# Kernel optimization log

Measured on AMD Instinct MI355X. Metric: run time of the kernel, lower is better.

Reference implementation:

```python
import jax
import jax.numpy as jnp
from jax import lax
import numpy as np

D_MODEL = 1024
BATCH = 4
SEQ = 4096
DEPTH = 2

CTX_LEN = 256
GRID_W = 64
ROPE_BASE = 10000.0
EPS = 1e-6
HALF = 0.5
N_MOD = 9
D_FF = 2816

A_HEADS = 4
A_DK = 32
A_DV = 64
A_CHUNK = 64
B_HEADS = 6
B_Q_RANK = 256
B_KV_RANK = 128
B_NOPE = 64
B_ROPE = 32
B_DV = 64
B_DQK = B_NOPE + B_ROPE
B_SCALE = B_DQK ** -0.5
DENSE_QBLOCK = 128
C_HEADS = 6
C_KV_HEADS = 2
C_GROUP = C_HEADS // C_KV_HEADS
C_DH = 64
C_SCALE = C_DH ** -0.5
WINDOW = 128
C_BLOCK = 128

IN_SIZES = (A_HEADS * A_DK, A_HEADS * A_DK, A_HEADS * A_DV, A_HEADS * A_DV, 4 * A_HEADS,
            B_Q_RANK, B_KV_RANK, B_ROPE,
            C_HEADS * C_DH, C_KV_HEADS * C_DH, C_KV_HEADS * C_DH)
D_IN = sum(IN_SIZES)
MIX_WIDTH = A_HEADS * A_DV + B_HEADS * B_DV + C_HEADS * C_DH


def rms_norm(x, g):
    xf = x.astype(jnp.float32)
    y = xf * lax.rsqrt(jnp.mean(xf * xf, axis=-1, keepdims=True) + EPS)
    return (y * g.astype(jnp.float32)).astype(x.dtype)


def modulate(h, g, shift, scale):
    return rms_norm(h, g) * (1 + scale) + shift


def swiglu(h, wi, wo):
    gt, up = jnp.split(h @ wi, 2, axis=-1)
    return (jax.nn.silu(gt) * up) @ wo


def rope_1d(x, pos):
    half = x.shape[-1] // 2
    inv = ROPE_BASE ** (-jnp.arange(half, dtype=jnp.float32) / half)
    ang = pos.astype(jnp.float32)[:, None] * inv
    cos = jnp.cos(ang)[:, None, :]
    sin = jnp.sin(ang)[:, None, :]
    xf = x.astype(jnp.float32)
    x1, x2 = xf[..., :half], xf[..., half:]
    return jnp.concatenate([x1 * cos - x2 * sin, x1 * sin + x2 * cos], axis=-1).astype(x.dtype)


def rope_2d(x, row, col):
    r = x.shape[-1] // 2
    return jnp.concatenate([rope_1d(x[..., :r], row), rope_1d(x[..., r:], col)], axis=-1)


def split_cols(p):
    return jnp.split(p, [int(i) for i in np.cumsum(IN_SIZES)[:-1]], axis=-1)


def mlstm_chunked(q, k, v, ig, lf, state):
    B, H, T, DK = q.shape
    L = A_CHUNK
    NC = T // L

    def to_chunks(a):
        return jnp.moveaxis(a.reshape((B, H, NC, L) + a.shape[3:]), 2, 0)

    mask = jnp.tril(jnp.ones((L, L), dtype=bool))

    def step(carry, inp):
        C, n, m = carry
        qq, kk, vv, ii, ff = inp
        b = jnp.cumsum(ff, axis=-1)
        dlog = jnp.where(mask, b[..., :, None] - b[..., None, :] + ii[..., None, :], -jnp.inf)
        inter = b + m[..., None]
        m_t = jnp.maximum(inter, jnp.max(dlog, axis=-1))
        w = jnp.exp(dlog - m_t[..., None])
        a_inter = jnp.exp(inter - m_t)
        s = jnp.einsum('bhtd,bhsd->bhts', qq, kk) * w
        num = a_inter[..., None] * jnp.einsum('bhtd,bhde->bhte', qq, C) + jnp.einsum('bhts,bhse->bhte', s, vv)
        den = a_inter * jnp.einsum('bhtd,bhd->bht', qq, n) + jnp.sum(s, axis=-1)
        h = num / jnp.maximum(jnp.abs(den), jnp.exp(-m_t))[..., None]
        b_last = b[..., -1]
        g = b_last[..., None] - b + ii
        m_new = jnp.maximum(b_last + m, jnp.max(g, axis=-1))
        decay = jnp.exp(b_last + m - m_new)
        wg = jnp.exp(g - m_new[..., None])
        C_new = decay[..., None, None] * C + jnp.einsum('bhs,bhsd,bhse->bhde', wg, kk, vv)
        n_new = decay[..., None] * n + jnp.einsum('bhs,bhsd->bhd', wg, kk)
        return (C_new, n_new, m_new), h

    state, hs = lax.scan(step, state, tuple(to_chunks(a) for a in (q, k, v, ig, lf)))
    h = jnp.moveaxis(hs, 0, 2).reshape(B, H, T, v.shape[-1])
    return h, state


def mlstm_branch(parts_l, parts_c, gate_b, out_norm, need_ctx):
    def prep(q, k, v, g):
        B, T, _ = q.shape

        def hd(a, d):
            return a.reshape(B, T, A_HEADS, d).transpose(0, 2, 1, 3).astype(jnp.float32)

        g = (g.astype(jnp.float32) + gate_b.astype(jnp.float32)).reshape(B, T, 4, A_HEADS).transpose(2, 0, 3, 1)
        return (hd(q, A_DK) * A_DK ** -0.5, hd(k, A_DK), hd(v, A_DV),
                g[0], jax.nn.log_sigmoid(g[1]), g[2], jax.nn.log_sigmoid(g[3]))

    def rev(a):
        return jnp.flip(a, axis=2)

    def both(q, k, v, ig_f, lf_f, ig_b, lf_b, st_f, st_b):
        h_f, st_f = mlstm_chunked(q, k, v, ig_f, lf_f, st_f)
        h_b, st_b = mlstm_chunked(rev(q), rev(k), rev(v), rev(ig_b), rev(lf_b), st_b)
        return h_f + rev(h_b), st_f, st_b

    def finish(h, o):
        B, _, T, _ = h.shape
        h = rms_norm(h.transpose(0, 2, 1, 3), out_norm.reshape(A_HEADS, A_DV))
        return (jax.nn.sigmoid(o.astype(jnp.float32)) * h.reshape(B, T, A_HEADS * A_DV)).astype(o.dtype)

    in_c = prep(parts_c[0], parts_c[1], parts_c[2], parts_c[4])
    in_l = prep(parts_l[0], parts_l[1], parts_l[2], parts_l[4])
    B = in_c[0].shape[0]
    zero = (jnp.zeros((B, A_HEADS, A_DK, A_DV), jnp.float32),
            jnp.zeros((B, A_HEADS, A_DK), jnp.float32),
            jnp.zeros((B, A_HEADS), jnp.float32))
    h_c, st_f, st_b = both(*in_c, zero, zero)
    h_l, _, _ = both(*in_l, st_f, st_b)
    y_l = finish(h_l, parts_l[3])
    y_c = finish(h_c, parts_c[3]) if need_ctx else None
    return y_l, y_c


def dense_attend(q, k, v, scale):
    s = jnp.einsum('bhqd,bhkd->bhqk', q, k).astype(jnp.float32) * scale
    p = jax.nn.softmax(s, axis=-1)
    return jnp.einsum('bhqk,bhkd->bhqd', p.astype(v.dtype), v)


def mla_branch(parts_l, parts_c, cq_norm, ckv_norm, w_uq, w_ukv, q_norm, k_norm, row, col, need_ctx):
    def heads(cq, ckv, kr, rotate):
        B, T, _ = cq.shape
        q = (rms_norm(cq, cq_norm) @ w_uq).reshape(B, T, B_HEADS, B_DQK)
        kv = (rms_norm(ckv, ckv_norm) @ w_ukv).reshape(B, T, B_HEADS, B_NOPE + B_DV)
        k = jnp.concatenate([kv[..., :B_NOPE], jnp.broadcast_to(kr[:, :, None, :], (B, T, B_HEADS, B_ROPE))], axis=-1)
        v = kv[..., B_NOPE:]
        q = rms_norm(q, q_norm)
        k = rms_norm(k, k_norm)
        if rotate:
            q = jnp.concatenate([q[..., :B_NOPE], rope_2d(q[..., B_NOPE:], row, col)], axis=-1)
            k = jnp.concatenate([k[..., :B_NOPE], rope_2d(k[..., B_NOPE:], row, col)], axis=-1)
        return q.transpose(0, 2, 1, 3), k.transpose(0, 2, 1, 3), v.transpose(0, 2, 1, 3)

    q_l, k_l, v_l = heads(parts_l[0], parts_l[1], parts_l[2], True)
    q_c, k_c, v_c = heads(parts_c[0], parts_c[1], parts_c[2], False)
    B, H, T, _ = q_l.shape
    k_all = jnp.concatenate([k_c, k_l], axis=2)
    v_all = jnp.concatenate([v_c, v_l], axis=2)
    nq = T // DENSE_QBLOCK
    qb = q_l.reshape(B, H, nq, DENSE_QBLOCK, B_DQK).transpose(2, 0, 1, 3, 4)
    ob = lax.map(lambda qq: dense_attend(qq, k_all, v_all, B_SCALE), qb)
    y_l = ob.transpose(1, 0, 3, 2, 4).reshape(B, T, H * B_DV)
    y_c = None
    if need_ctx:
        y_c = dense_attend(q_c, k_c, v_c, B_SCALE).transpose(0, 2, 1, 3).reshape(B, q_c.shape[2], H * B_DV)
    return y_l, y_c


def gqa_branch(parts_l, parts_c, q_norm, k_norm, sink, row, col, need_ctx):
    def heads(q, k, v, rotate):
        B, T, _ = q.shape
        q = rms_norm(q.reshape(B, T, C_HEADS, C_DH), q_norm)
        k = rms_norm(k.reshape(B, T, C_KV_HEADS, C_DH), k_norm)
        v = v.reshape(B, T, C_KV_HEADS, C_DH)
        if rotate:
            q = rope_2d(q, row, col)
            k = rope_2d(k, row, col)
        q = q.reshape(B, T, C_KV_HEADS, C_GROUP, C_DH).transpose(0, 2, 3, 1, 4)
        return q, k.transpose(0, 2, 1, 3), v.transpose(0, 2, 1, 3)

    q_l, k_l, v_l = heads(parts_l[0], parts_l[1], parts_l[2], True)
    q_c, k_c, v_c = heads(parts_c[0], parts_c[1], parts_c[2], False)
    B, KVH, G, T, dh = q_l.shape
    n_ctx = k_c.shape[2]
    nb = T // C_BLOCK
    sink_h = sink.astype(jnp.float32).reshape(C_KV_HEADS, C_GROUP)

    def band(a):
        ap = jnp.pad(a, ((0, 0), (0, 0), (C_BLOCK, C_BLOCK), (0, 0))).reshape(B, KVH, nb + 2, C_BLOCK, dh)
        return jnp.concatenate([ap[:, :, :-2], ap[:, :, 1:-1], ap[:, :, 2:]], axis=3)

    kb, vb = band(k_l), band(v_l)
    qb = q_l.reshape(B, KVH, G, nb, C_BLOCK, dh)
    s_band = jnp.einsum('bkgnqd,bknsd->bkgnqs', qb, kb).astype(jnp.float32) * C_SCALE
    blk = jnp.arange(nb)[:, None, None] * C_BLOCK
    qpos = blk + jnp.arange(C_BLOCK)[None, :, None]
    kpos = blk - C_BLOCK + jnp.arange(3 * C_BLOCK)[None, None, :]
    valid = (jnp.abs(qpos - kpos) <= WINDOW) & (kpos >= 0) & (kpos < T)
    s_band = jnp.where(valid, s_band, -jnp.inf)
    s_ctx = jnp.einsum('bkgnqd,bkcd->bkgnqc', qb, k_c).astype(jnp.float32) * C_SCALE
    s_sink = jnp.broadcast_to(sink_h[None, :, :, None, None, None], s_ctx.shape[:-1] + (1,))
    p = jax.nn.softmax(jnp.concatenate([s_sink, s_ctx, s_band], axis=-1), axis=-1)
    o = (jnp.einsum('bkgnqc,bkcd->bkgnqd', p[..., 1:1 + n_ctx].astype(v_c.dtype), v_c)
         + jnp.einsum('bkgnqs,bknsd->bkgnqd', p[..., 1 + n_ctx:].astype(vb.dtype), vb))
    y_l = o.reshape(B, KVH, G, T, dh).transpose(0, 3, 1, 2, 4).reshape(B, T, C_HEADS * C_DH)
    y_c = None
    if need_ctx:
        s = jnp.einsum('bkgtd,bkcd->bkgtc', q_c, k_c).astype(jnp.float32) * C_SCALE
        s0 = jnp.broadcast_to(sink_h[None, :, :, None, None], s.shape[:-1] + (1,))
        pc = jax.nn.softmax(jnp.concatenate([s0, s], axis=-1), axis=-1)[..., 1:]
        oc = jnp.einsum('bkgtc,bkcd->bkgtd', pc.astype(v_c.dtype), v_c)
        y_c = oc.transpose(0, 3, 1, 2, 4).reshape(B, n_ctx, C_HEADS * C_DH)
    return y_l, y_c


def token_mix(h_l, h_c, w_in, mlstm_gate_b, mlstm_out_norm, mla_cq_norm, mla_ckv_norm, mla_w_uq, mla_w_ukv,
              mla_q_norm, mla_k_norm, gqa_q_norm, gqa_k_norm, gqa_sink, row, col, need_ctx):
    p_l = split_cols(h_l @ w_in)
    p_c = split_cols(h_c @ w_in)
    ya_l, ya_c = mlstm_branch(p_l[0:5], p_c[0:5], mlstm_gate_b, mlstm_out_norm, need_ctx)
    yb_l, yb_c = mla_branch(p_l[5:8], p_c[5:8], mla_cq_norm, mla_ckv_norm, mla_w_uq, mla_w_ukv,
                            mla_q_norm, mla_k_norm, row, col, need_ctx)
    yc_l, yc_c = gqa_branch(p_l[8:11], p_c[8:11], gqa_q_norm, gqa_k_norm, gqa_sink, row, col, need_ctx)
    y_l = jnp.concatenate([ya_l, yb_l, yc_l], axis=-1)
    y_c = jnp.concatenate([ya_c, yb_c, yc_c], axis=-1) if need_ctx else None
# ... rest of the reference not shown
```

## Files before the change

### kernel.hip

```cpp
#include <hip/hip_runtime.h>
#include <cstdio>
#include <cstdint>
#define MK_N_LAUNCHES 1
namespace pg8 {
#define PG8_LAS __attribute__((address_space(3)))
typedef unsigned short bf16_t;
typedef short bf16x8 __attribute__((ext_vector_type(8)));
typedef float f32x4 __attribute__((ext_vector_type(4)));
typedef unsigned u32x4 __attribute__((ext_vector_type(4)));
constexpr int BM = 256, BK = 64, HALF = 128, HTB = HALF * BK * 2  , STAGE_BYTES = 8 * HTB, NXCD = 8, WGM = 8;

__host__ __device__ __forceinline__ int lds_byte(int r, int c) { const int st = (r >> 4) * 2 + (c >> 5), rr = r & 15, cc = c & 31, ob = rr * 64 + cc * 2; return st * 1024 + (ob ^ (((ob >> 9) & 1) << 5)); }
__host__ __device__ __forceinline__ void stage_rc(int b, int& R, int& C) { const int st = b / 1024, sb = b % 1024, swz = sb ^ (((sb >> 9) & 1) << 5); R = (st >> 1) * 16 + swz / 64; C = (st & 1) * 32 + (swz % 64) / 2; }
__host__ __device__ __forceinline__ int perm32(int rho) { const int n = rho >> 4, i = rho & 15; return 8 * (i >> 2) + 4 * n + (i & 3); }

struct Unit { int pm, pn, kt0, nt, half; };
struct Gemm { const bf16_t* A; const bf16_t* Bt; int M, N, K; };

struct StaticOrder {
    int nM, nN, nwg, G, c, ntK;
    __host__ __device__ void init(int M, int N, int G_, int c_, int K_) { nM = M / BM; nN = N / BM; nwg = nM * nN; G = G_; c = c_; ntK = K_ / BK; }
    __host__ __device__ bool next(int i, Unit& u) const {
        const long L = (long)i * G + c; if (L >= nwg) return false;
        int wgid = (int)L; { const int q = nwg / NXCD, r = nwg % NXCD, xcd = wgid % NXCD, off = wgid / NXCD; wgid = (xcd < r ? xcd * (q + 1) : r * (q + 1) + (xcd - r) * q) + off; }
        const int nig = WGM * nN, gid = wgid / nig, fm = gid * WGM, gsz = (nM - fm) < WGM ? (nM - fm) : WGM;
        u.pm = fm + ((wgid % nig) % gsz); u.pn = (wgid % nig) / gsz; u.kt0 = 0; u.nt = ntK; u.half = 0; return true;
    }
    __device__ __forceinline__ void a_ready(const Unit&) const {}
    __device__ __forceinline__ void done(const Unit&) const {}
};

struct SplitOrder {
    StaticOrder lat; int NS, ntS;
    __host__ __device__ void init(int N, int K, int G_, int c_, int NS_) { lat.init(16384, N, G_, c_, K); NS = NS_; ntS = NS_ ? (K / BK) / NS_ : 0; }
    __host__ __device__ bool next(int i, Unit& u) const {
        if (lat.G == lat.nwg && i < 2 && lat.c < 16 * NS) i = 1 - i;
        const long L = (long)i * lat.G + lat.c; if (L < lat.nwg) return lat.next(i, u);
        const int idx = (int)(L - lat.nwg); if (idx >= 16 * NS) return false;
        const int tile = idx / NS, sl = idx % NS; u.pm = 64 + (tile >> 2); u.pn = tile & 3; u.kt0 = sl * ntS; u.nt = ntS; u.half = 0; return true;
    }
    __device__ __forceinline__ void a_ready(const Unit&) const {}
    __device__ __forceinline__ void done(const Unit&) const {}
};

struct InprojOrder {
    StaticOrder full7; int G, c;
    __host__ __device__ void init(int G_, int c_, int K) { full7.init(17408, 7 * 256, G_, c_, K); G = G_; c = c_; }
    __host__ __device__ bool next(int i, Unit& u) const {
        if (G != 256) { if (i > 0) return false; u.pm = 0; u.pn = 0; u.kt0 = 0; u.nt = full7.ntK; u.half = 0; return c == 0; }
        if (i == 0 || (i == 1 && c < 220)) { const bool ok = full7.next(i, u); if (ok && u.pn >= 3) u.pn += 1; return ok; }
        int hidx;
        if (i == 1) hidx = c - 220;
        else if (i == 2 && c >= 220 && c < 252) hidx = 36 + (c - 220);
        else return false;
        u.pm = hidx; u.pn = 3; u.kt0 = 0; u.nt = full7.ntK; u.half = 1; return true;
    }
    __device__ __forceinline__ void a_ready(const Unit&) const {}
    __device__ __forceinline__ void done(const Unit&) const {}
};

struct UpOrder {
    int G, c;
// ... 419 lines not shown
            const f32x4* sh4 = (const f32x4*)modp(F_MOD, l, s, 3 * which); const f32x4* sc4 = (const f32x4*)modp(F_MOD, l, s, 3 * which + 1);
            f32x4 gs[4], sh[4];
#pragma unroll
            for (int j = 0; j < 4; ++j) { const f32x4 g = g4[lane + 64 * j], sc = sc4[lane + 64 * j]; sh[j] = sh4[lane + 64 * j]; gs[j] = g * (sc + 1.f); }
            float ss = 0.f;
#pragma unroll
            for (int j = 0; j < 4; ++j) ss += cur[j].x * cur[j].x + cur[j].y * cur[j].y + cur[j].z * cur[j].z + cur[j].w * cur[j].w;
            ss = wave_sum(ss);
            const float rstd = rsqrtf(ss * (1.f / D) + EPS);
            uint2* o = (uint2*)(F_XN + (size_t)m * D);
#pragma unroll
            for (int j = 0; j < 4; ++j) { const f32x4 y = cur[j] * rstd * gs[j] + sh[j]; uint2 r; r.x = pk2(y.x, y.y); r.y = pk2(y.z, y.w); o[lane + 64 * j] = r; }
#pragma unroll
            for (int j = 0; j < 4; ++j) cur[j] = nxt[j];
        }
    }
    if (Mrows > ML) {
        LAS float* xs = (LAS float*)(F.lds);
        for (int r0 = F.vcu * 4; r0 < MC; r0 += F.G * 4) {
            const int row = r0 + (F.wave >> 1), hf = F.wave & 1;
            f32x4* xr = (f32x4*)(F_XBC + (size_t)row * D) + hf * 128;
            f32x4 v[2];
#pragma unroll
            for (int j = 0; j < 2; ++j) v[j] = xr[lane + 64 * j];
            if (npend > 0) {
                f32x4 t[11][2];
#pragma unroll
                for (int s = 0; s < 11; ++s) { const int sc_ = s < npend ? s : npend - 1; const f32x4* sr = (const f32x4*)(slab + ((size_t)sc_ * MC + row) * D) + hf * 128;
#pragma unroll
                    for (int j = 0; j < 2; ++j) t[s][j] = sr[lane + 64 * j]; }
                f32x4 a[2] = {{0.f, 0.f, 0.f, 0.f}, {0.f, 0.f, 0.f, 0.f}};
#pragma unroll
                for (int s = 0; s < 11; ++s) { const float w = s < npend ? 1.f : 0.f;
#pragma unroll
                    for (int j = 0; j < 2; ++j) a[j] += t[s][j] * w; }
#pragma unroll
                for (int j = 0; j < 2; ++j) { v[j] += ((const f32x4*)pgate)[hf * 128 + lane + 64 * j] * pcoef * a[j]; xr[lane + 64 * j] = v[j]; }
            }
            float ss = 0.f;
#pragma unroll
            for (int j = 0; j < 2; ++j) ss += v[j].x * v[j].x + v[j].y * v[j].y + v[j].z * v[j].z + v[j].w * v[j].w;
            ss = wave_sum(ss);
            __syncthreads();
            if (lane == 0) xs[F.wave] = ss;
            __syncthreads();
            ss = xs[F.wave] + xs[F.wave ^ 1];
            const float rstd = rsqrtf(ss * (1.f / D) + EPS);
            const f32x4* sh4 = (const f32x4*)modp(F_MOD, l, 4, 3 * which) + hf * 128; const f32x4* sc4 = (const f32x4*)modp(F_MOD, l, 4, 3 * which + 1) + hf * 128;
            uint2* o = (uint2*)(F_XN + (size_t)(ML + row) * D) + hf * 128;
#pragma unroll
            for (int j = 0; j < 2; ++j) {
                f32x4 g = g4[hf * 128 + lane + 64 * j], sh = sh4[lane + 64 * j], sc = sc4[lane + 64 * j];
                uint2 r; r.x = pk2(v[j].x * rstd * g.x * (1.f + sc.x) + sh.x, v[j].y * rstd * g.y * (1.f + sc.y) + sh.y);
                r.y = pk2(v[j].z * rstd * g.z * (1.f + sc.z) + sh.z, v[j].w * rstd * g.w * (1.f + sc.w) + sh.w);
                o[lane + 64 * j] = r;
            }
        }
    }
}
__device__ __forceinline__ f32x4 ld_bf4(const bf16_t* p) { uint2 w = *(const uint2*)p; f32x4 r; r.x = __uint_as_float(w.x << 16); r.y = __uint_as_float(w.x & 0xffff0000u); r.z = __uint_as_float(w.y << 16); r.w = __uint_as_float(w.y & 0xffff0000u); return r; }
__device__ __forceinline__ f32x4 cvt_bf4(uint2 w) { f32x4 r; r.x = __uint_as_float(w.x << 16); r.y = __uint_as_float(w.x & 0xffff0000u); r.z = __uint_as_float(w.y << 16); r.w = __uint_as_float(w.y & 0xffff0000u); return r; }
__device__ __forceinline__ void st_bf4(bf16_t* p, float a, float b, float c, float d) { uint2 r; r.x = pk2(a, b); r.y = pk2(c, d); *(uint2*)p = r; }

__device__ __forceinline__ void rope64(float (&v)[4], int l16, int prow, int pcolp) {
    int d0 = 4 * l16; int pos = d0 < 32 ? prow : pcolp; int dd0 = d0 & 31; bool first = dd0 < 16;
#pragma unroll
    for (int i = 0; i < 4; ++i) {
        float other = xchg4(v[i], l16);
        int fi = (dd0 & 15) + i;
        float inv = exp2f(-(float)fi * (13.287712379549449f / 16.f));
        float s, c; sincos_b((float)pos * inv, s, c);
        v[i] = first ? (v[i] * c - other * s) : (other * s + v[i] * c);
    }
}
__device__ __forceinline__ void rope32(float (&v)[4], int l8, int prow, int pcolp) {
    int rd0 = 4 * l8; int pos = rd0 < 16 ? prow : pcolp; int r16 = rd0 & 15; bool first = r16 < 8;
#pragma unroll
    for (int i = 0; i < 4; ++i) {
        float other = xchg2(v[i]);
        int fi = (r16 & 7) + i;
        float inv = exp2f(-(float)fi * (13.287712379549449f / 8.f));
        float s, c; sincos_b((float)pos * inv, s, c);
        v[i] = first ? (v[i] * c - other * s) : (other * s + v[i] * c);
    }
}
__device__ __forceinline__ void ph_prepA(Frame& F, int l) {
    OPAQUE_TID(F);
    const int gw = F.vcu * 8 + F.wave, NGW = F.G * 8, lane = F.lane, l16 = lane & 15;
    const float* cq_norm = F.in[I_CQN] + l * 256; const float* ckv_norm = F.in[I_CKVN] + l * 128; const float* gq_norm = F.in[I_GQN] + l * 64; const float* gk_norm = F.in[I_GKN] + l * 64;
    uint2 nraw[4];
    { const bf16_t* pr = F_P16B + (size_t)(gw < M ? gw : 0) * 1024 + 4 * lane;
#pragma unroll
      for (int j = 0; j < 4; ++j) nraw[j] = *(const uint2*)(pr + 256 * j); }
    for (int m = gw; m < M; m += NGW) {
        RowInfo ri = rowinfo(m); const bool lat = !ri.isctx; const int prow = ri.t >> 6, pcl = ri.t & 63;
        const f32x4 v0 = cvt_bf4(nraw[0]), v1 = cvt_bf4(nraw[1]), v2 = cvt_bf4(nraw[2]), v3 = cvt_bf4(nraw[3]);
        { const int mn = m + NGW < M ? m + NGW : m; const bf16_t* pr = F_P16B + (size_t)mn * 1024 + 4 * lane;
#pragma unroll
          for (int j = 0; j < 4; ++j) nraw[j] = *(const uint2*)(pr + 256 * j); }
        { float ss = wave_sum(v0.x * v0.x + v0.y * v0.y + v0.z * v0.z + v0.w * v0.w); float rstd = rsqrtf(ss * (1.f / 256.f) + EPS);
          f32x4 g = ((const f32x4*)cq_norm)[lane]; st_bf4(F_CKN + (size_t)m * 384 + 4 * lane, v0.x * rstd * g.x, v0.y * rstd * g.y, v0.z * rstd * g.z, v0.w * rstd * g.w); }
        { float p = lane < 32 ? (v1.x * v1.x + v1.y * v1.y + v1.z * v1.z + v1.w * v1.w) : 0.f; float ss = wave_sum(p); float rstd = rsqrtf(ss * (1.f / 128.f) + EPS);
          if (lane < 32) { f32x4 g = ((const f32x4*)ckv_norm)[lane]; st_bf4(F_CKN + (size_t)m * 384 + 256 + 4 * lane, v1.x * rstd * g.x, v1.y * rstd * g.y, v1.z * rstd * g.z, v1.w * rstd * g.w); } }
#pragma unroll
        for (int part = 0; part < 2; ++part) {
            f32x4 x = part ? v2 : v1; const bool ok = part ? true : lane >= 32; const int hq = part ? 2 + (lane >> 4) : ((lane >> 4) & 1);
            float ss = x.x * x.x + x.y * x.y + x.z * x.z + x.w * x.w;
            ss = sum16(ss);
            float rstd = rsqrtf(ss * (1.f / 64.f) + EPS); f32x4 g = ((const f32x4*)gq_norm)[l16];
            float v[4] = {x.x * rstd * g.x, x.y * rstd * g.y, x.z * rstd * g.z, x.w * rstd * g.w};
            float vr[4] = {v[0], v[1], v[2], v[3]}; rope64(vr, l16, prow, pcl);
            if (lat) { v[0] = vr[0]; v[1] = vr[1]; v[2] = vr[2]; v[3] = vr[3]; }
            constexpr float QSC = 0.125f * 1.4426950408889634f;
            if (ok) st_bf4(F_QC + (((size_t)ri.b * 6 + hq) * TS + ri.sp) * 64 + 4 * l16, v[0] * QSC, v[1] * QSC, v[2] * QSC, v[3] * QSC);
        }
        { const int kvh = (lane & 31) >> 4; const bool isk = lane < 32; f32x4 x = v3;
          float ss = x.x * x.x + x.y * x.y + x.z * x.z + x.w * x.w;
          ss = sum16(ss);
          float rstd = rsqrtf(ss * (1.f / 64.f) + EPS); f32x4 g = ((const f32x4*)gk_norm)[l16];
          float v[4] = {x.x * rstd * g.x, x.y * rstd * g.y, x.z * rstd * g.z, x.w * rstd * g.w};
          float vr[4] = {v[0], v[1], v[2], v[3]}; rope64(vr, l16, prow, pcl);
          if (lat) { v[0] = vr[0]; v[1] = vr[1]; v[2] = vr[2]; v[3] = vr[3]; }
          const size_t off = (((size_t)ri.b * 2 + kvh) * TS + ri.sp) * 64 + 4 * l16;
          if (isk) st_bf4(F_KC + off, v[0], v[1], v[2], v[3]); else st_bf4(F_VC + off, x.x, x.y, x.z, x.w); }
    }
}
__device__ __forceinline__ void ph_prepB(Frame& F, int l) {
    OPAQUE_TID(F);
    const int gw = ((F.vcu + F.G / 2) % F.G) * 8 + F.wave, NGW = F.G * 8, lane = F.lane, l32 = lane & 31, d0 = 4 * l32;
    const float* q_norm = F.in[I_MQN] + l * 96; const float* k_norm = F.in[I_MKN] + l * 96;
    f32x4 nkr; uint2 nq[3], nkv[3];
    { const int m0 = gw < M ? gw : 0; nkr = *(const f32x4*)(F_G32 + (size_t)m0 * 64 + 16 + 4 * (lane & 7));
#pragma unroll
      for (int j = 0; j < 3; ++j) { nq[j] = *(const uint2*)(F_QUP + (size_t)m0 * 768 + 256 * j + 4 * lane); nkv[j] = *(const uint2*)(F_KVUP + (size_t)m0 * 768 + 256 * j + 4 * lane); } }
    for (int m = gw; m < M; m += NGW) {
        RowInfo ri = rowinfo(m); const bool lat = !ri.isctx; const int prow = ri.t >> 6, pcl = ri.t & 63;
        f32x4 kr = nkr; if (lane >= 8) kr = (f32x4){0.f, 0.f, 0.f, 0.f};
        uint2 qraw[3], kvraw[3];
#pragma unroll
        for (int j = 0; j < 3; ++j) { qraw[j] = nq[j]; kvraw[j] = nkv[j]; }
        { const int mn = m + NGW < M ? m + NGW : m; nkr = *(const f32x4*)(F_G32 + (size_t)mn * 64 + 16 + 4 * (lane & 7));
#pragma unroll
          for (int j = 0; j < 3; ++j) { nq[j] = *(const uint2*)(F_QUP + (size_t)mn * 768 + 256 * j + 4 * lane); nkv[j] = *(const uint2*)(F_KVUP + (size_t)mn * 768 + 256 * j + 4 * lane); } }
        float krr[4];
        { f32x4 gk = ((const f32x4*)k_norm)[16 + (lane & 7)]; float kv_[4] = {kr.x * gk.x, kr.y * gk.y, kr.z * gk.z, kr.w * gk.w}; float kvr_[4] = {kv_[0], kv_[1], kv_[2], kv_[3]};
          rope32(kvr_, lane & 7, prow, pcl);
#pragma unroll
          for (int i = 0; i < 4; ++i) krr[i] = lat ? kvr_[i] : kv_[i]; }
        float sskr = kr.x * kr.x + kr.y * kr.y + kr.z * kr.z + kr.w * kr.w; sskr = __int_as_float(__builtin_amdgcn_readfirstlane(__float_as_int(sum16(sskr))));
#pragma unroll
        for (int j = 0; j < 3; ++j) {
            const int h = 2 * j + (lane >> 5);
            { f32x4 xq = cvt_bf4(qraw[j]);
              float x[4] = {xq.x, xq.y, xq.z, xq.w}; if (d0 >= 96) { x[0] = x[1] = x[2] = x[3] = 0.f; }
              float ss = x[0] * x[0] + x[1] * x[1] + x[2] * x[2] + x[3] * x[3];
              ss = sum32(ss);
              float rstd = rsqrtf(ss * (1.f / 96.f) + EPS);
              f32x4 g = {0.f, 0.f, 0.f, 0.f}; if (d0 < 96) g = ((const f32x4*)q_norm)[l32];
              float v[4] = {x[0] * rstd * g.x, x[1] * rstd * g.y, x[2] * rstd * g.z, x[3] * rstd * g.w};
              float vr[4] = {v[0], v[1], v[2], v[3]};
              rope32(vr, (l32 - 16) & 7, prow, pcl);
              if (lat && l32 >= 16 && l32 < 24) { v[0] = vr[0]; v[1] = vr[1]; v[2] = vr[2]; v[3] = vr[3]; }
              constexpr float QSB = 0.10206207261596575f * 1.4426950408889634f;
              if (d0 < 96) st_bf4(F_QB + (((size_t)ri.b * 6 + h) * TS + ri.sp) * 96 + d0, v[0] * QSB, v[1] * QSB, v[2] * QSB, v[3] * QSB); }
            { f32x4 xk = cvt_bf4(kvraw[j]);
              float x[4] = {xk.x, xk.y, xk.z, xk.w};
              float ss = d0 < 64 ? (x[0] * x[0] + x[1] * x[1] + x[2] * x[2] + x[3] * x[3]) : 0.f;
              ss = sum32(ss);
              float rstd = rsqrtf((ss + sskr) * (1.f / 96.f) + EPS);
              const size_t kbase = (((size_t)ri.b * 6 + h) * TS + ri.sp) * 96;
              if (d0 < 64) { f32x4 g = ((const f32x4*)k_norm)[l32]; st_bf4(F_KB + kbase + d0, x[0] * rstd * g.x, x[1] * rstd * g.y, x[2] * rstd * g.z, x[3] * rstd * g.w); }
              else { *(uint2*)(F_VB + (((size_t)ri.b * 6 + h) * TS + ri.sp) * 64 + (d0 - 64)) = kvraw[j]; }
#pragma unroll
              for (int hh = 0; hh < 2; ++hh) {
                  const float rs = __int_as_float(hh ? __builtin_amdgcn_readlane(__float_as_int(rstd), 32) : __builtin_amdgcn_readlane(__float_as_int(rstd), 0));
                  if (lane < 8) st_bf4(F_KB + (((size_t)ri.b * 6 + 2 * j + hh) * TS + ri.sp) * 96 + 64 + 4 * lane, krr[0] * rs, krr[1] * rs, krr[2] * rs, krr[3] * rs);
              } }
        }
    }
}
using pg8::Unit;
__device__ __forceinline__ float swg(float g, float u) { return (g * u) * __builtin_amdgcn_rcpf(1.f + __builtin_amdgcn_exp2f(-g)); }
struct EpiSwiglu { static constexpr bool PERM = true, AFTER_DRAIN = false; bf16_t* hid;
    __device__ __forceinline__ void operator()(const pg8::f32x4 (&acc)[2][2][4][2], const Unit& u, int wr, int wc, int fr_, int fq_) const {
        int fr = fr_, fq = fq_; asm volatile("" : "+v"(fr), "+v"(fq));
#ifdef PROBE_EPI2
        for (int rep_ = 0; rep_ < 2; ++rep_) { asm volatile("" ::: "memory");
#endif
        const int row0 = u.pm * 256 + wr * 64 + fr, hc = u.pn * 128 + wc * 32 + 8 * fq;
#pragma unroll
        for (int ai = 0; ai < 2; ++ai)
#pragma unroll
            for (int m = 0; m < 4; ++m) { const pg8::f32x4 g0 = acc[ai][0][m][0], g1 = acc[ai][0][m][1], u0 = acc[ai][1][m][0], u1 = acc[ai][1][m][1];
                u32x4 w; w.x = pg8::cvt_pk_bf16(swg(g0[0], u0[0]), swg(g0[1], u0[1])); w.y = pg8::cvt_pk_bf16(swg(g0[2], u0[2]), swg(g0[3], u0[3]));
                w.z = pg8::cvt_pk_bf16(swg(g1[0], u1[0]), swg(g1[1], u1[1])); w.w = pg8::cvt_pk_bf16(swg(g1[2], u1[2]), swg(g1[3], u1[3]));
                *(u32x4*)(hid + (size_t)(row0 + ai * 128 + m * 16) * DFF + hc) = w; }
#ifdef PROBE_EPI2
        }
#endif
    }
};
struct EpiResid { static constexpr bool PERM = false, AFTER_DRAIN = false; const float* baseL; float* outL; float* slab; const float* modl  ; int gate; float coef;
    __device__ __forceinline__ void operator()(const pg8::f32x4 (&acc)[2][2][4][2], const Unit& u, int wr, int wc, int fr_, int fq_) const {
        int fr = fr_, fq = fq_; asm volatile("" : "+v"(fr), "+v"(fq));
        const int col0 = u.pn * 256 + wc * 32 + 4 * fq;
        if (u.pm >= ML / 256) {
            float* sp = slab + ((size_t)(u.kt0 / u.nt) * MC + (u.pm * 256 - ML) + wr * 64 + fr) * D + col0;
#pragma unroll
            for (int ai = 0; ai < 2; ++ai)
#pragma unroll
                for (int m = 0; m < 4; ++m)
#pragma unroll
                    for (int bj = 0; bj < 2; ++bj)
#pragma unroll
                        for (int n = 0; n < 2; ++n) *(pg8::f32x4*)(sp + (size_t)(ai * 128 + m * 16) * D + bj * 128 + n * 16) = acc[ai][bj][m][n];
            return;
        }
        const int s = u.pm / (T / 256); const int rb = u.pm * 256 + wr * 64 + fr;
        const float* gp = modl + ((size_t)s * 9 + gate) * D;
        pg8::f32x4 gv[2][2];
#pragma unroll
        for (int bj = 0; bj < 2; ++bj)
#pragma unroll
            for (int n = 0; n < 2; ++n) gv[bj][n] = *(const pg8::f32x4*)(gp + col0 + bj * 128 + n * 16) * coef;
#ifdef PROBE_EPIR2
#pragma unroll 1
        for (int rep_ = 0; rep_ < 2; ++rep_) { asm volatile("" ::: "memory"); const float cz = rep_ ? 1.f : 0.f; const float* baseL = rep_ ? this->outL : this->baseL;
#pragma unroll
        for (int ai = 0; ai < 2; ++ai)
#pragma unroll
            for (int m = 0; m < 4; ++m) { const size_t off = (size_t)(rb + ai * 128 + m * 16) * D + col0;
#pragma unroll
                for (int bj = 0; bj < 2; ++bj)
#pragma unroll
                    for (int n = 0; n < 2; ++n) { const pg8::f32x4 bs = *(const pg8::f32x4*)(baseL + off + bj * 128 + n * 16); *(pg8::f32x4*)(outL + off + bj * 128 + n * 16) = bs + gv[bj][n] * cz * acc[ai][bj][m][n]; }
                if (m & 1) asm volatile("" ::: "memory"); }
        }
        return;
// ... 20 lines not shown
__device__ __forceinline__ u32x4 pack8(const pg8::f32x4& a, const pg8::f32x4& b) { u32x4 w; w.x = pg8::cvt_pk_bf16(a[0], a[1]); w.y = pg8::cvt_pk_bf16(a[2], a[3]); w.z = pg8::cvt_pk_bf16(b[0], b[1]); w.w = pg8::cvt_pk_bf16(b[2], b[3]); return w; }
struct EpiInproj { static constexpr bool PERM = true, AFTER_DRAIN = false; bf16_t* pa; float* g32; bf16_t* pb;
    __device__ __forceinline__ void operator()(const pg8::f32x4 (&acc)[2][2][4][2], const Unit& u, int wr, int wc, int fr_, int fq_) const {
        int fr = fr_, fq = fq_; asm volatile("" : "+v"(fr), "+v"(fq));
        const int row0 = u.pm * 256 + wr * 64 + fr, c0 = wc * 32 + 8 * fq;
        if (u.pn == 3) {
            if (wc < 2) {
#pragma unroll
                for (int ai = 0; ai < 2; ++ai)
#pragma unroll
                    for (int m = 0; m < 4; ++m) { float* p = g32 + (size_t)(row0 + ai * 128 + m * 16) * 64 + c0; *(pg8::f32x4*)p = acc[ai][0][m][0]; *(pg8::f32x4*)(p + 4) = acc[ai][0][m][1]; }
            }
            return;
        }
        bf16_t* dst = u.pn < 3 ? pa + (size_t)row0 * 768 + u.pn * 256 + c0 : pb + (size_t)row0 * 1024 + (u.pn - 4) * 256 + c0; const size_t ld = u.pn < 3 ? 768 : 1024;
#pragma unroll
        for (int ai = 0; ai < 2; ++ai)
#pragma unroll
            for (int m = 0; m < 4; ++m)
#pragma unroll
                for (int bj = 0; bj < 2; ++bj) *(u32x4*)(dst + (size_t)(ai * 128 + m * 16) * ld + bj * 128) = pack8(acc[ai][bj][m][0], acc[ai][bj][m][1]);
    }
};
struct EpiUp { static constexpr bool PERM = true, AFTER_DRAIN = false; bf16_t* qup; bf16_t* kvup;
    __device__ __forceinline__ void operator()(const pg8::f32x4 (&acc)[2][2][4][2], const Unit& u, int wr, int wc, int fr_, int fq_) const {
        int fr = fr_, fq = fq_; asm volatile("" : "+v"(fr), "+v"(fq));
        const int row0 = u.pm * 256 + wr * 64 + fr, c0 = wc * 32 + 8 * fq;
        bf16_t* dst = (u.pn < 3 ? qup + u.pn * 256 : kvup + (u.pn - 3) * 256) + (size_t)row0 * 768 + c0;
#pragma unroll
        for (int ai = 0; ai < 2; ++ai)
#pragma unroll
            for (int m = 0; m < 4; ++m)
#pragma unroll
                for (int bj = 0; bj < 2; ++bj) *(u32x4*)(dst + (size_t)(ai * 128 + m * 16) * 768 + bj * 128) = pack8(acc[ai][bj][m][0], acc[ai][bj][m][1]);
    }
};

constexpr int LOCW = 2112, NCS = 68;
#define F_LOC ((float*)(F.ws + WS_LOC))
__device__ __forceinline__ int mls_cs(int isctx, int j, int dir) { return isctx ? (dir ? 3 - j : j) : 4 + (dir ? 63 - j : j); }
template <int NE>
__device__ __forceinline__ void ph_mlstm_m2(Frame& F, int widx, int nw) {
    OPAQUE_TID(F);
    constexpr int TPS = (2080 + NE - 1) / NE;
    const int g = widx * 512 + F.tid; if (g >= 32 * TPS) return;
    const int seq = g / TPS, r = g % TPS;
    float* base = F_LOC + (size_t)seq * NCS * LOCW + r;
    bool ok[NE]; float val[NE]; float m = 0.f;
#pragma unroll
    for (int j = 0; j < NE; ++j) { ok[j] = r + j * TPS < 2080; val[j] = 0.f; }
// ... 81 lines not shown
            sa = MFMA32(kf[0], qf[0], z16);
#pragma unroll
            for (int ks = 1; ks < NKS; ++ks) sa = MFMA32(kf[ks], qf[ks], sa);
            float rs = 0.f;
#pragma unroll
            for (int blk = 0; blk < 4; ++blk) {
                const int bb = (blk + boff) & 3, bn = (blk + 1 + boff) & 3;
                const LAS unsigned char* vp = Vb + (bb >> 1) * 8192 + (32 * (bb & 1)) * 64;
                v4i16_t vl[2][2], vh[2][2];
#pragma unroll
                for (int s = 0; s < 2; ++s) { vl[0][s] = vtr(vp + (16 * s) * 64); vh[0][s] = vtr(vp + (16 * s + 8) * 64); vl[1][s] = vtr(vp + 4096 + (16 * s) * 64); vh[1][s] = vtr(vp + 4096 + (16 * s + 8) * 64); }
                if (blk < 3) {
#pragma unroll
                    for (int ks = 0; ks < NKS; ++ks) kf[ks] = *(const LAS bf16x8*)(Kt + (32 * bn) * KSTR + 32 * ks);
                }
#ifdef PROBE_LDS2
                { bf16x8 dk[NKS];
#pragma unroll
                  for (int ks = 0; ks < NKS; ++ks) { dk[ks] = *(const LAS bf16x8*)(Kt + (32 * bb) * KSTR + 32 * ks); asm volatile("" :: "v"(dk[ks])); } }
#endif
                __builtin_amdgcn_sched_barrier(0);
                if (BAND && p >= 2) {
                    const int kb0 = qpos0 - 128 + 128 * (p - 2) + 32 * bb;
#pragma unroll
                    for (int i = 0; i < 16; ++i) { const int kp = kb0 + crow(i, h); const int d0 = qpos - kp; if (!(kp >= 0 && kp < T && d0 <= 128 && d0 >= -128)) sa[i] = -INFINITY; }
                }
#pragma unroll
                for (int ks = 0; ks < NKS; ++ks) {
                    if (blk < 3) sb = MFMA32(kf[ks], qf[ks], ks == 0 ? z16 : sb);
#ifndef ATT_NOPIN
                    __builtin_amdgcn_sched_barrier(0);
#endif
#pragma unroll
                    for (int i = (16 * ks) / NKS; i < (16 * (ks + 1)) / NKS; ++i) { sa[i] = __builtin_amdgcn_exp2f(sa[i]); rs += sa[i]; }
#ifndef ATT_NOPIN
                    __builtin_amdgcn_sched_barrier(0);
#else
                    __builtin_amdgcn_sched_group_barrier(0x8, 1, 0); __builtin_amdgcn_sched_group_barrier(0x2, 6, 0);
#endif
                }
                bf16x8 pf[2];
#pragma unroll
                for (int s = 0; s < 2; ++s) { u32x4 a = {cvtpk(sa[8 * s], sa[8 * s + 1]), cvtpk(sa[8 * s + 2], sa[8 * s + 3]), cvtpk(sa[8 * s + 4], sa[8 * s + 5]), cvtpk(sa[8 * s + 6], sa[8 * s + 7])}; pf[s] = __builtin_bit_cast(bf16x8, a); }
                __builtin_amdgcn_sched_barrier(0);
#pragma unroll
                for (int s = 0; s < 2; ++s) {
                    const v4i16_t lo0 = vl[0][s], hi0 = vh[0][s], lo1 = vl[1][s], hi1 = vh[1][s];
                    const bf16x8 va0 = {lo0[0], lo0[1], lo0[2], lo0[3], hi0[0], hi0[1], hi0[2], hi0[3]}; const bf16x8 va1 = {lo1[0], lo1[1], lo1[2], lo1[3], hi1[0], hi1[1], hi1[2], hi1[3]};
// ... 288 lines not shown
                } break;
            case 2: case 12: case 9: {
                const bool isout = sp == 9; const int K = isout ? D : DFF;
                pg8::Gemm g{isout ? F_Y : F_HID, F.wl(l, isout ? W_OUT : (sp == 2 ? W_1O : W_2O)), Mrows, D, K}; pg8::SplitOrder S; S.init(D, K, F.G, (int)blockIdx.x, Mrows == M ? (isout ? 4 : 11) : 0);
                EpiResid E{xl, F.out, isout ? slabO : slabD, modl, isout ? 5 : (sp == 2 ? 2 : 8), isout ? 1.0f : 0.5f};
#ifdef PROBE_DUP
                if (rep == 0 && sp == PROBE_DUP) E.coef = 0.f;
#endif
                pg8::gemm_phase<EpiResid, pg8::SplitOrder, true, true>(F.lds + RING_OFF, g, S, E); } break;
            case 4: {
                const bool split = (F.G == 256); const int Gg = split ? 184 : F.G;
                if ((int)blockIdx.x >= Gg) { cv_l0 = l; cv_r0 = CV_NA; cv_n0 = CV_NB; cv_nt = CV_NB + (l + 1 < DEPTH ? CV_NA : 0); cv_gw = ((int)blockIdx.x - Gg) * 8 + F.wave; cv_ngw = (F.G - Gg) * 8; break; }
                pg8::Gemm g{F_XN, F.wl(l, W_IN), M, 2048, D}; pg8::StaticOrder S; S.init(M, 2048, Gg, (int)blockIdx.x, D);
                EpiInproj E{F_P16A, F_G32, F_P16B};
                pg8::gemm_phase<EpiInproj, pg8::StaticOrder, true, true>(F.lds + RING_OFF, g, S, E); } break;
            case 5: {
#pragma unroll 1
                for (int s_ = 0; s_ < 2; ++s_) { if (((s_ ^ F.vcu) & 1) == 0) ph_prepA(F, l); else ph_mlstm_m1b(F, l); __syncthreads(); }
                } break;
            case 6: {
                const int Gg = (F.G == 256) ? 204 : F.G;
                if ((int)blockIdx.x >= Gg) { ph_mlstm_m2<3>(F, (int)blockIdx.x - Gg, F.G - Gg); break; }
                pg8::Gemm g{F_CKN, F.wl(l, W_UP), M, 1536, 384}; pg8::UpOrder S; S.init(Gg, (int)blockIdx.x);
                EpiUp E{F_QUP, F_KVUP};
                pg8::gemm_phase<EpiUp, pg8::UpOrder, true, true>(F.lds + RING_OFF, g, S, E); } break;
            case 7: { if (F.G != 256) ph_mlstm_m2<1>(F, F.vcu, F.G); ph_prepB(F, l);
#ifdef PROBE_PREPB2
                __syncthreads(); ph_prepB(F, l);
#endif
                } break;
            case 8: { ph_mixers(F, l, rep); } break;
            default: break;
            }
        }
        if (cv_nt > 0) { __syncthreads(); p0_weights(F, cv_l0, cv_r0, cv_n0, cv_nt, cv_gw, cv_ngw); }
        }
#ifdef PROBE_DUP
        if (rep == 0 && ((ph > 0 && (ph - 1) % 13 == PROBE_DUP) || (ph == 0 && PROBE_DUP == 100))) { rep = 1; --ph; xcd_barrier(bar); continue; }
        rep = 0;
#endif
        if (ph + 1 < hi) xcd_barrier(bar);
    }
}

extern "C" void kernel_launch(void* const* d_in, const int* in_sizes, int n_in, void* d_out, int out_size, void* d_ws, size_t ws_size, hipStream_t stream) {
    static int grid = 0;
    if (grid == 0) {
// ... 21 lines not shown
```

Measured before the change: 2.194 ms.

## Trim index math, store split-K slabs in bf16, fuse V scatter into up-proj epilogue

Several unrelated micro-optimisations land together. Tile-order decoding swaps divisions for shift and multiply-high reciprocals, and the context split-K slab partials are stored and read as bf16 instead of fp32, halving that traffic at some cost in precision. The MLA up-projection epilogue now scatters the V half straight into the V buffer, so the later prep pass no longer copies it, and the rope-key stores are merged into one wave-wide store. Windowed attention skips per-element masking for fully interior blocks, and address math uses 24-bit multiplies; the SplitOrder first-iteration swap is also removed.

```diff
diff --git a/kernel.hip b/kernel.hip
--- a/kernel.hip
+++ b/kernel.hip
@@ -18,26 +18,27 @@
 struct Gemm { const bf16_t* A; const bf16_t* Bt; int M, N, K; };
 
 struct StaticOrder {
-    int nM, nN, nwg, G, c, ntK;
-    __host__ __device__ void init(int M, int N, int G_, int c_, int K_) { nM = M / BM; nN = N / BM; nwg = nM * nN; G = G_; c = c_; ntK = K_ / BK; }
+    int nM, nN, nwg, G, c, ntK, mgN;
+    __host__ __device__ void init(int M, int N, int G_, int c_, int K_) { nM = M / BM; nN = N / BM; nwg = nM * nN; G = G_; c = c_; ntK = K_ / BK; mgN = (1 << 20) / nN + 1; }
     __host__ __device__ bool next(int i, Unit& u) const {
-        const long L = (long)i * G + c; if (L >= nwg) return false;
-        int wgid = (int)L; { const int q = nwg / NXCD, r = nwg % NXCD, xcd = wgid % NXCD, off = wgid / NXCD; wgid = (xcd < r ? xcd * (q + 1) : r * (q + 1) + (xcd - r) * q) + off; }
-        const int nig = WGM * nN, gid = wgid / nig, fm = gid * WGM, gsz = (nM - fm) < WGM ? (nM - fm) : WGM;
-        u.pm = fm + ((wgid % nig) % gsz); u.pn = (wgid % nig) / gsz; u.kt0 = 0; u.nt = ntK; u.half = 0; return true;
+        const int L = i * G + c; if (L >= nwg) return false;
+        int wgid = L; { const int q = nwg >> 3, r = nwg & 7, xcd = wgid & 7, off = wgid >> 3; wgid = (xcd < r ? xcd * (q + 1) : r * (q + 1) + (xcd - r) * q) + off; }
+        static_assert(WGM == 8 && NXCD == 8, "shifts below");
+        const int nig = WGM * nN, gid = ((wgid >> 3) * mgN) >> 20, rem = wgid - gid * nig, fm = gid * WGM, gsz = (nM - fm) < WGM ? (nM - fm) : WGM;
+        int po, pq; if (gsz == 8) { po = rem & 7; pq = rem >> 3; } else if (gsz == 4) { po = rem & 3; pq = rem >> 2; } else { po = rem % gsz; pq = rem / gsz; }
+        u.pm = fm + po; u.pn = pq; u.kt0 = 0; u.nt = ntK; u.half = 0; return true;
     }
     __device__ __forceinline__ void a_ready(const Unit&) const {}
     __device__ __forceinline__ void done(const Unit&) const {}
 };
 
 struct SplitOrder {
-    StaticOrder lat; int NS, ntS;
-    __host__ __device__ void init(int N, int K, int G_, int c_, int NS_) { lat.init(16384, N, G_, c_, K); NS = NS_; ntS = NS_ ? (K / BK) / NS_ : 0; }
+    StaticOrder lat; int NS, ntS, mgS;
+    __host__ __device__ void init(int N, int K, int G_, int c_, int NS_) { lat.init(16384, N, G_, c_, K); NS = NS_; ntS = NS_ ? (K / BK) / NS_ : 0; mgS = NS_ ? (1 << 20) / NS_ + 1 : 0; }
     __host__ __device__ bool next(int i, Unit& u) const {
-        if (lat.G == lat.nwg && i < 2 && lat.c < 16 * NS) i = 1 - i;
         const long L = (long)i * lat.G + lat.c; if (L < lat.nwg) return lat.next(i, u);
         const int idx = (int)(L - lat.nwg); if (idx >= 16 * NS) return false;
-        const int tile = idx / NS, sl = idx % NS; u.pm = 64 + (tile >> 2); u.pn = tile & 3; u.kt0 = sl * ntS; u.nt = ntS; u.half = 0; return true;
+        const int tile = (idx * mgS) >> 20, sl = idx - tile * NS; u.pm = 64 + (tile >> 2); u.pn = tile & 3; u.kt0 = sl * ntS; u.nt = ntS; u.half = 0; return true;
     }
     __device__ __forceinline__ void a_ready(const Unit&) const {}
     __device__ __forceinline__ void done(const Unit&) const {}
@@ -503,20 +504,18 @@
             f32x4* xr = (f32x4*)(F_XBC + (size_t)row * D) + hf * 128;
             f32x4 v[2];
 #pragma unroll
-            for (int j = 0; j < 2; ++j) v[j] = xr[lane + 64 * j];
+            for (int j = 0; j < 2; ++j) v[j] = xr[2 * lane + j];
             if (npend > 0) {
-                f32x4 t[11][2];
-#pragma unroll
-                for (int s = 0; s < 11; ++s) { const int sc_ = s < npend ? s : npend - 1; const f32x4* sr = (const f32x4*)(slab + ((size_t)sc_ * MC + row) * D) + hf * 128;
-#pragma unroll
-                    for (int j = 0; j < 2; ++j) t[s][j] = sr[lane + 64 * j]; }
-                f32x4 a[2] = {{0.f, 0.f, 0.f, 0.f}, {0.f, 0.f, 0.f, 0.f}};
+                u32x4 t[11];
+#pragma unroll
+                for (int s = 0; s < 11; ++s) { const int sc_ = s < npend ? s : npend - 1; t[s] = ((const u32x4*)((const bf16_t*)slab + ((size_t)sc_ * MC + row) * D + hf * 512))[lane]; }
+                f32x4 a8[2] = {{0.f, 0.f, 0.f, 0.f}, {0.f, 0.f, 0.f, 0.f}};
 #pragma unroll
                 for (int s = 0; s < 11; ++s) { const float w = s < npend ? 1.f : 0.f;
-#pragma unroll
-                    for (int j = 0; j < 2; ++j) a[j] += t[s][j] * w; }
-#pragma unroll
-                for (int j = 0; j < 2; ++j) { v[j] += ((const f32x4*)pgate)[hf * 128 + lane + 64 * j] * pcoef * a[j]; xr[lane + 64 * j] = v[j]; }
+                    a8[0] += (f32x4){__uint_as_float(t[s].x << 16), __uint_as_float(t[s].x & 0xffff0000u), __uint_as_float(t[s].y << 16), __uint_as_float(t[s].y & 0xffff0000u)} * w;
+                    a8[1] += (f32x4){__uint_as_float(t[s].z << 16), __uint_as_float(t[s].z & 0xffff0000u), __uint_as_float(t[s].w << 16), __uint_as_float(t[s].w & 0xffff0000u)} * w; }
+#pragma unroll
+                for (int j = 0; j < 2; ++j) { v[j] += ((const f32x4*)pgate)[hf * 128 + 2 * lane + j] * pcoef * a8[j]; xr[2 * lane + j] = v[j]; }
             }
             float ss = 0.f;
 #pragma unroll
@@ -531,10 +530,10 @@
             uint2* o = (uint2*)(F_XN + (size_t)(ML + row) * D) + hf * 128;
 #pragma unroll
             for (int j = 0; j < 2; ++j) {
-                f32x4 g = g4[hf * 128 + lane + 64 * j], sh = sh4[lane + 64 * j], sc = sc4[lane + 64 * j];
+                f32x4 g = g4[hf * 128 + 2 * lane + j], sh = sh4[2 * lane + j], sc = sc4[2 * lane + j];
                 uint2 r; r.x = pk2(v[j].x * rstd * g.x * (1.f + sc.x) + sh.x, v[j].y * rstd * g.y * (1.f + sc.y) + sh.y);
                 r.y = pk2(v[j].z * rstd * g.z * (1.f + sc.z) + sh.z, v[j].w * rstd * g.w * (1.f + sc.w) + sh.w);
-                o[lane + 64 * j] = r;
+                o[2 * lane + j] = r;
             }
         }
     }
@@ -580,9 +579,9 @@
 #pragma unroll
           for (int j = 0; j < 4; ++j) nraw[j] = *(const uint2*)(pr + 256 * j); }
         { float ss = wave_sum(v0.x * v0.x + v0.y * v0.y + v0.z * v0.z + v0.w * v0.w); float rstd = rsqrtf(ss * (1.f / 256.f) + EPS);
-          f32x4 g = ((const f32x4*)cq_norm)[lane]; st_bf4(F_CKN + (size_t)m * 384 + 4 * lane, v0.x * rstd * g.x, v0.y * rstd * g.y, v0.z * rstd * g.z, v0.w * rstd * g.w); }
+          f32x4 g = ((const f32x4*)cq_norm)[lane]; st_bf4(F_CKN + (size_t)(__umul24((unsigned)m, 384u) + 4u * lane), v0.x * rstd * g.x, v0.y * rstd * g.y, v0.z * rstd * g.z, v0.w * rstd * g.w); }
         { float p = lane < 32 ? (v1.x * v1.x + v1.y * v1.y + v1.z * v1.z + v1.w * v1.w) : 0.f; float ss = wave_sum(p); float rstd = rsqrtf(ss * (1.f / 128.f) + EPS);
-          if (lane < 32) { f32x4 g = ((const f32x4*)ckv_norm)[lane]; st_bf4(F_CKN + (size_t)m * 384 + 256 + 4 * lane, v1.x * rstd * g.x, v1.y * rstd * g.y, v1.z * rstd * g.z, v1.w * rstd * g.w); } }
+          if (lane < 32) { f32x4 g = ((const f32x4*)ckv_norm)[lane]; st_bf4(F_CKN + (size_t)(__umul24((unsigned)m, 384u) + 256u + 4u * lane), v1.x * rstd * g.x, v1.y * rstd * g.y, v1.z * rstd * g.z, v1.w * rstd * g.w); } }
 #pragma unroll
         for (int part = 0; part < 2; ++part) {
             f32x4 x = part ? v2 : v1; const bool ok = part ? true : lane >= 32; const int hq = part ? 2 + (lane >> 4) : ((lane >> 4) & 1);
@@ -593,7 +592,7 @@
             float vr[4] = {v[0], v[1], v[2], v[3]}; rope64(vr, l16, prow, pcl);
             if (lat) { v[0] = vr[0]; v[1] = vr[1]; v[2] = vr[2]; v[3] = vr[3]; }
             constexpr float QSC = 0.125f * 1.4426950408889634f;
-            if (ok) st_bf4(F_QC + (((size_t)ri.b * 6 + hq) * TS + ri.sp) * 64 + 4 * l16, v[0] * QSC, v[1] * QSC, v[2] * QSC, v[3] * QSC);
+            if (ok) st_bf4(F_QC + (size_t)(__umul24(__umul24((unsigned)(ri.b * 6 + hq), (unsigned)TS) + (unsigned)ri.sp, 64u) + 4u * l16), v[0] * QSC, v[1] * QSC, v[2] * QSC, v[3] * QSC);
         }
         { const int kvh = (lane & 31) >> 4; const bool isk = lane < 32; f32x4 x = v3;
           float ss = x.x * x.x + x.y * x.y + x.z * x.z + x.w * x.w;
@@ -602,7 +601,7 @@
           float v[4] = {x.x * rstd * g.x, x.y * rstd * g.y, x.z * rstd * g.z, x.w * rstd * g.w};
           float vr[4] = {v[0], v[1], v[2], v[3]}; rope64(vr, l16, prow, pcl);
           if (lat) { v[0] = vr[0]; v[1] = vr[1]; v[2] = vr[2]; v[3] = vr[3]; }
-          const size_t off = (((size_t)ri.b * 2 + kvh) * TS + ri.sp) * 64 + 4 * l16;
+          const size_t off = (size_t)(__umul24(__umul24((unsigned)(ri.b * 2 + kvh), (unsigned)TS) + (unsigned)ri.sp, 64u) + 4u * l16);
           if (isk) st_bf4(F_KC + off, v[0], v[1], v[2], v[3]); else st_bf4(F_VC + off, x.x, x.y, x.z, x.w); }
     }
 }
@@ -610,25 +609,28 @@
     OPAQUE_TID(F);
     const int gw = ((F.vcu + F.G / 2) % F.G) * 8 + F.wave, NGW = F.G * 8, lane = F.lane, l32 = lane & 31, d0 = 4 * l32;
     const float* q_norm = F.in[I_MQN] + l * 96; const float* k_norm = F.in[I_MKN] + l * 96;
+    const int KVC_ = 4 * lane - ((lane & 16) ? 64 : 0);
     f32x4 nkr; uint2 nq[3], nkv[3];
     { const int m0 = gw < M ? gw : 0; nkr = *(const f32x4*)(F_G32 + (size_t)m0 * 64 + 16 + 4 * (lane & 7));
 #pragma unroll
-      for (int j = 0; j < 3; ++j) { nq[j] = *(const uint2*)(F_QUP + (size_t)m0 * 768 + 256 * j + 4 * lane); nkv[j] = *(const uint2*)(F_KVUP + (size_t)m0 * 768 + 256 * j + 4 * lane); } }
+      for (int j = 0; j < 3; ++j) { nq[j] = *(const uint2*)(F_QUP + (size_t)m0 * 768 + 256 * j + 4 * lane); nkv[j] = *(const uint2*)(F_KVUP + (size_t)m0 * 768 + 256 * j + KVC_); } }
     for (int m = gw; m < M; m += NGW) {
         RowInfo ri = rowinfo(m); const bool lat = !ri.isctx; const int prow = ri.t >> 6, pcl = ri.t & 63;
-        f32x4 kr = nkr; if (lane >= 8) kr = (f32x4){0.f, 0.f, 0.f, 0.f};
+        const f32x4 kra = nkr;
+        f32x4 kr = kra; if (lane >= 8) kr = (f32x4){0.f, 0.f, 0.f, 0.f};
         uint2 qraw[3], kvraw[3];
 #pragma unroll
         for (int j = 0; j < 3; ++j) { qraw[j] = nq[j]; kvraw[j] = nkv[j]; }
         { const int mn = m + NGW < M ? m + NGW : m; nkr = *(const f32x4*)(F_G32 + (size_t)mn * 64 + 16 + 4 * (lane & 7));
 #pragma unroll
-          for (int j = 0; j < 3; ++j) { nq[j] = *(const uint2*)(F_QUP + (size_t)mn * 768 + 256 * j + 4 * lane); nkv[j] = *(const uint2*)(F_KVUP + (size_t)mn * 768 + 256 * j + 4 * lane); } }
+          for (int j = 0; j < 3; ++j) { nq[j] = *(const uint2*)(F_QUP + (size_t)mn * 768 + 256 * j + 4 * lane); nkv[j] = *(const uint2*)(F_KVUP + (size_t)mn * 768 + 256 * j + KVC_); } }
         float krr[4];
-        { f32x4 gk = ((const f32x4*)k_norm)[16 + (lane & 7)]; float kv_[4] = {kr.x * gk.x, kr.y * gk.y, kr.z * gk.z, kr.w * gk.w}; float kvr_[4] = {kv_[0], kv_[1], kv_[2], kv_[3]};
+        { f32x4 gk = ((const f32x4*)k_norm)[16 + (lane & 7)]; float kv_[4] = {kra.x * gk.x, kra.y * gk.y, kra.z * gk.z, kra.w * gk.w}; float kvr_[4] = {kv_[0], kv_[1], kv_[2], kv_[3]};
           rope32(kvr_, lane & 7, prow, pcl);
 #pragma unroll
           for (int i = 0; i < 4; ++i) krr[i] = lat ? kvr_[i] : kv_[i]; }
         float sskr = kr.x * kr.x + kr.y * kr.y + kr.z * kr.z + kr.w * kr.w; sskr = __int_as_float(__builtin_amdgcn_readfirstlane(__float_as_int(sum16(sskr))));
+        float rk[6];
 #pragma unroll
         for (int j = 0; j < 3; ++j) {
             const int h = 2 * j + (lane >> 5);
@@ -643,21 +645,19 @@
               rope32(vr, (l32 - 16) & 7, prow, pcl);
               if (lat && l32 >= 16 && l32 < 24) { v[0] = vr[0]; v[1] = vr[1]; v[2] = vr[2]; v[3] = vr[3]; }
               constexpr float QSB = 0.10206207261596575f * 1.4426950408889634f;
-              if (d0 < 96) st_bf4(F_QB + (((size_t)ri.b * 6 + h) * TS + ri.sp) * 96 + d0, v[0] * QSB, v[1] * QSB, v[2] * QSB, v[3] * QSB); }
+              if (d0 < 96) st_bf4(F_QB + (size_t)(__umul24(__umul24((unsigned)(ri.b * 6 + h), (unsigned)TS) + (unsigned)ri.sp, 96u) + (unsigned)d0), v[0] * QSB, v[1] * QSB, v[2] * QSB, v[3] * QSB); }
             { f32x4 xk = cvt_bf4(kvraw[j]);
               float x[4] = {xk.x, xk.y, xk.z, xk.w};
               float ss = d0 < 64 ? (x[0] * x[0] + x[1] * x[1] + x[2] * x[2] + x[3] * x[3]) : 0.f;
               ss = sum32(ss);
               float rstd = rsqrtf((ss + sskr) * (1.f / 96.f) + EPS);
-              const size_t kbase = (((size_t)ri.b * 6 + h) * TS + ri.sp) * 96;
+              const size_t kbase = (size_t)__umul24(__umul24((unsigned)(ri.b * 6 + h), (unsigned)TS) + (unsigned)ri.sp, 96u);
               if (d0 < 64) { f32x4 g = ((const f32x4*)k_norm)[l32]; st_bf4(F_KB + kbase + d0, x[0] * rstd * g.x, x[1] * rstd * g.y, x[2] * rstd * g.z, x[3] * rstd * g.w); }
-              else { *(uint2*)(F_VB + (((size_t)ri.b * 6 + h) * TS + ri.sp) * 64 + (d0 - 64)) = kvraw[j]; }
-#pragma unroll
-              for (int hh = 0; hh < 2; ++hh) {
-                  const float rs = __int_as_float(hh ? __builtin_amdgcn_readlane(__float_as_int(rstd), 32) : __builtin_amdgcn_readlane(__float_as_int(rstd), 0));
-                  if (lane < 8) st_bf4(F_KB + (((size_t)ri.b * 6 + 2 * j + hh) * TS + ri.sp) * 96 + 64 + 4 * lane, krr[0] * rs, krr[1] * rs, krr[2] * rs, krr[3] * rs);
-              } }
-        }
+
+              rk[2 * j] = __int_as_float(__builtin_amdgcn_readlane(__float_as_int(rstd), 0)); rk[2 * j + 1] = __int_as_float(__builtin_amdgcn_readlane(__float_as_int(rstd), 32)); }
+        }
+        { const int g = lane >> 3; const float rs = g == 0 ? rk[0] : (g == 1 ? rk[1] : (g == 2 ? rk[2] : (g == 3 ? rk[3] : (g == 4 ? rk[4] : rk[5]))));
+          if (lane < 48) st_bf4(F_KB + (size_t)(__umul24(__umul24((unsigned)(ri.b * 6 + g), (unsigned)TS) + (unsigned)ri.sp, 96u) + 64u + 4u * (lane & 7)), krr[0] * rs, krr[1] * rs, krr[2] * rs, krr[3] * rs); }
     }
 }
 using pg8::Unit;
@@ -686,7 +686,7 @@
         int fr = fr_, fq = fq_; asm volatile("" : "+v"(fr), "+v"(fq));
         const int col0 = u.pn * 256 + wc * 32 + 4 * fq;
         if (u.pm >= ML / 256) {
-            float* sp = slab + ((size_t)(u.kt0 / u.nt) * MC + (u.pm * 256 - ML) + wr * 64 + fr) * D + col0;
+            bf16_t* sp = (bf16_t*)slab + ((size_t)(u.kt0 / u.nt) * MC + (u.pm * 256 - ML) + wr * 64 + fr) * D + col0;
 #pragma unroll
             for (int ai = 0; ai < 2; ++ai)
 #pragma unroll
@@ -694,7 +694,8 @@
 #pragma unroll
                     for (int bj = 0; bj < 2; ++bj)
 #pragma unroll
-                        for (int n = 0; n < 2; ++n) *(pg8::f32x4*)(sp + (size_t)(ai * 128 + m * 16) * D + bj * 128 + n * 16) = acc[ai][bj][m][n];
+                        for (int n = 0; n < 2; ++n) { const pg8::f32x4 a = acc[ai][bj][m][n]; uint2 w; w.x = pg8::cvt_pk_bf16(a[0], a[1]); w.y = pg8::cvt_pk_bf16(a[2], a[3]);
+                            *(uint2*)(sp + (size_t)(ai * 128 + m * 16) * D + bj * 128 + n * 16) = w; }
             return;
         }
         const int s = u.pm / (T / 256); const int rb = u.pm * 256 + wr * 64 + fr;
@@ -761,10 +762,19 @@
                 for (int bj = 0; bj < 2; ++bj) *(u32x4*)(dst + (size_t)(ai * 128 + m * 16) * ld + bj * 128) = pack8(acc[ai][bj][m][0], acc[ai][bj][m][1]);
     }
 };
-struct EpiUp { static constexpr bool PERM = true, AFTER_DRAIN = false; bf16_t* qup; bf16_t* kvup;
+struct EpiUp { static constexpr bool PERM = true, AFTER_DRAIN = false; bf16_t* qup; bf16_t* kvup; bf16_t* vb;
     __device__ __forceinline__ void operator()(const pg8::f32x4 (&acc)[2][2][4][2], const Unit& u, int wr, int wc, int fr_, int fq_) const {
         int fr = fr_, fq = fq_; asm volatile("" : "+v"(fr), "+v"(fq));
         const int row0 = u.pm * 256 + wr * 64 + fr, c0 = wc * 32 + 8 * fq;
+        if (u.pn >= 3 && wc >= 2) {
+#pragma unroll
+            for (int ai = 0; ai < 2; ++ai)
+#pragma unroll
+                for (int m = 0; m < 4; ++m) { const RowInfo ri = rowinfo(row0 + ai * 128 + m * 16);
+#pragma unroll
+                    for (int bj = 0; bj < 2; ++bj) *(u32x4*)(vb + (size_t)(__umul24(__umul24((unsigned)(ri.b * 6 + 2 * (u.pn - 3) + bj), (unsigned)TS) + (unsigned)ri.sp, 64u) + (unsigned)(c0 - 64))) = pack8(acc[ai][bj][m][0], acc[ai][bj][m][1]); }
+            return;
+        }
         bf16_t* dst = (u.pn < 3 ? qup + u.pn * 256 : kvup + (u.pn - 3) * 256) + (size_t)row0 * 768 + c0;
 #pragma unroll
         for (int ai = 0; ai < 2; ++ai)
@@ -892,8 +902,11 @@
                 __builtin_amdgcn_sched_barrier(0);
                 if (BAND && p >= 2) {
                     const int kb0 = qpos0 - 128 + 128 * (p - 2) + 32 * bb;
-#pragma unroll
-                    for (int i = 0; i < 16; ++i) { const int kp = kb0 + crow(i, h); const int d0 = qpos - kp; if (!(kp >= 0 && kp < T && d0 <= 128 && d0 >= -128)) sa[i] = -INFINITY; }
+                    const int r0w = qpos0 + 32 * wave; const bool inside = kb0 >= 0 && kb0 + 31 < T && kb0 >= r0w + 31 - 128 && kb0 + 31 <= r0w + 128;
+                    if (!inside) {
+#pragma unroll
+                        for (int i = 0; i < 16; ++i) { const int kp = kb0 + crow(i, h); const int d0 = qpos - kp; if (!(kp >= 0 && kp < T && d0 <= 128 && d0 >= -128)) sa[i] = -INFINITY; }
+                    }
                 }
 #pragma unroll
                 for (int ks = 0; ks < NKS; ++ks) {
@@ -1228,7 +1241,7 @@
                 const int Gg = (F.G == 256) ? 204 : F.G;
                 if ((int)blockIdx.x >= Gg) { ph_mlstm_m2<3>(F, (int)blockIdx.x - Gg, F.G - Gg); break; }
                 pg8::Gemm g{F_CKN, F.wl(l, W_UP), M, 1536, 384}; pg8::UpOrder S; S.init(Gg, (int)blockIdx.x);
-                EpiUp E{F_QUP, F_KVUP};
+                EpiUp E{F_QUP, F_KVUP, F_VB};
                 pg8::gemm_phase<EpiUp, pg8::UpOrder, true, true>(F.lds + RING_OFF, g, S, E); } break;
             case 7: { if (F.G != 256) ph_mlstm_m2<1>(F, F.vcu, F.G); ph_prepB(F, l);
 #ifdef PROBE_PREPB2
```

Result: faster. 2.128 ms (median of 3 runs) (-3.0%).
